# Performance work log

Measured on AMD Instinct MI355X. Metric: run time of the kernel, lower is better.

Reference implementation:

```python
"""Hybrid decoder trunk, YOCO-style dual path, DEPTH layers over all positions.

Layers 0..N_A-1 (self path): short gated convolution mixer + squared-ReLU MLP.
After the last short-conv layer (including its MLP and post-norm) the MLA key/value
side (compressed latent c_kv, its RMSNorm, per-head up-projected k_nope / v and the
decoupled rotary key k_pe) is computed ONCE and shared by all later MLA layers.
Layers N_A..DEPTH-1 (cross path): multi-head latent attention (own query-side
low-rank projections and output projection) + squared-ReLU MLP.
Every sub-layer uses DeepNorm post-normalisation x <- LN(alpha*x + f(x)).

Inputs: x (BATCH, SEQ, D_MODEL) float32 plus learned parameters.
Output: (BATCH, SEQ, D_MODEL).
"""
import jax, jax.numpy as jnp
from jax import lax

D_MODEL = 2048
BATCH = 4
SEQ = 2048
DEPTH = 4

N_A = DEPTH // 2
N_B = DEPTH - N_A
D_FF = 4 * D_MODEL
CONV_WIDTH = 3
N_HEADS = 16
QK_NOPE = 128
QK_ROPE = 64
V_HEAD = 128
Q_LORA = 512
KV_LORA = 512
ROPE_THETA = 10000.0
Q_BLOCK = 128
ALPHA = (2 * DEPTH) ** 0.25
BETA = (8 * DEPTH) ** -0.25
LN_EPS = 1e-5
RMS_EPS = 1e-6


def layer_norm(x, g, b):
    xf = x.astype(jnp.float32)
    mu = jnp.mean(xf, axis=-1, keepdims=True)
    var = jnp.mean(jnp.square(xf - mu), axis=-1, keepdims=True)
    y = (xf - mu) * lax.rsqrt(var + LN_EPS) * g.astype(jnp.float32) + b.astype(jnp.float32)
    return y.astype(x.dtype)


def rms_norm(x, g):
    xf = x.astype(jnp.float32)
    y = xf * lax.rsqrt(jnp.mean(jnp.square(xf), axis=-1, keepdims=True) + RMS_EPS)
    return (y * g.astype(jnp.float32)).astype(x.dtype)


def rope_tables(seq, dim):
    inv = 1.0 / (ROPE_THETA ** (jnp.arange(0, dim, 2, dtype=jnp.float32) / dim))
    ang = jnp.arange(seq, dtype=jnp.float32)[:, None] * inv[None, :]
    return jnp.cos(ang), jnp.sin(ang)


def apply_rope(x, cos, sin):
    xf = x.astype(jnp.float32)
    half = xf.shape[-1] // 2
    x1, x2 = xf[..., :half], xf[..., half:]
    out = jnp.concatenate([x1 * cos - x2 * sin, x2 * cos + x1 * sin], axis=-1)
    return out.astype(x.dtype)


def short_conv_mixer(x, w_in, conv_w, w_out):
    bcu = x @ w_in
    gate_b, gate_c, u = jnp.split(bcu, 3, axis=-1)
    v = gate_c * u
    y = lax.conv_general_dilated(
        v, conv_w[:, None, :].astype(v.dtype),
        window_strides=(1,), padding=[(CONV_WIDTH - 1, 0)],
        dimension_numbers=("NWC", "WIO", "NWC"), feature_group_count=v.shape[-1])
    return (gate_b * y) @ w_out


def shared_latent_kv(h, w_dkv, kv_norm_g, w_ukv, cos, sin):
    bsz, seq, _ = h.shape
    ckv = h @ w_dkv
    c = rms_norm(ckv[..., :KV_LORA], kv_norm_g)
    k_pe = apply_rope(ckv[..., KV_LORA:], cos, sin)
    kv = (c @ w_ukv).reshape(bsz, seq, N_HEADS, QK_NOPE + V_HEAD)
    return kv[..., :QK_NOPE], k_pe, kv[..., QK_NOPE:]


def mla_mixer(x, w_dq, q_norm_g, w_uq, w_o, k_nope, k_pe, v, cos, sin):
    bsz, seq, _ = x.shape
    q = (rms_norm(x @ w_dq, q_norm_g) @ w_uq).reshape(bsz, seq, N_HEADS, QK_NOPE + QK_ROPE)
    q_nope = q[..., :QK_NOPE]
    q_pe = apply_rope(q[..., QK_NOPE:], cos[:, None, :], sin[:, None, :])
    nb = seq // Q_BLOCK
    scale = (QK_NOPE + QK_ROPE) ** -0.5
    k_pos = jnp.arange(seq)

    def to_blocks(t):
        return jnp.moveaxis(t.reshape(bsz, nb, Q_BLOCK, *t.shape[2:]), 1, 0)

    def attend_block(args):
        qn, qp, blk = args
        s = (jnp.einsum("bqhd,bkhd->bhqk", qn, k_nope)
             + jnp.einsum("bqhr,bkr->bhqk", qp, k_pe)).astype(jnp.float32) * scale
        q_pos = blk * Q_BLOCK + jnp.arange(Q_BLOCK)
        mask = k_pos[None, :] <= q_pos[:, None]
        s = jnp.where(mask[None, None], s, -jnp.inf)
        p = jax.nn.softmax(s, axis=-1).astype(v.dtype)
        return jnp.einsum("bhqk,bkhd->bqhd", p, v)

    o = lax.map(attend_block, (to_blocks(q_nope), to_blocks(q_pe), jnp.arange(nb)))
    o = jnp.moveaxis(o, 0, 1).reshape(bsz, seq, N_HEADS * V_HEAD)
    return o @ w_o


def sq_relu_mlp(x, w1, w2):
    return jnp.square(jax.nn.relu(x @ w1)) @ w2


def setup_inputs(seed: int = 0) -> dict:
    key = jax.random.key(seed)
    ks = jax.random.split(key, 16)
    f32 = jnp.float32

    def dense(k, shape, fan_in, scale=1.0):
        return jax.random.normal(k, shape, f32) * (scale * fan_in ** -0.5)

    return {
        "x": jax.random.normal(ks[0], (BATCH, SEQ, D_MODEL), f32),
        "ln_g": 1.0 + 0.02 * jax.random.normal(ks[1], (DEPTH, 2, D_MODEL), f32),
        "ln_b": 0.02 * jax.random.normal(ks[2], (DEPTH, 2, D_MODEL), f32),
        "conv_w_in": dense(ks[3], (N_A, D_MODEL, 3 * D_MODEL), D_MODEL),
        "conv_w": dense(ks[4], (N_A, CONV_WIDTH, D_MODEL), CONV_WIDTH),
        "conv_w_out": dense(ks[5], (N_A, D_MODEL, D_MODEL), D_MODEL, BETA),
        "kv_w_dkv": dense(ks[6], (D_MODEL, KV_LORA + QK_ROPE), D_MODEL),
        "kv_norm_g": 1.0 + 0.02 * jax.random.normal(ks[7], (KV_LORA,), f32),
        "kv_w_ukv": dense(ks[8], (KV_LORA, N_HEADS * (QK_NOPE + V_HEAD)), KV_LORA),
        "mla_w_dq": dense(ks[9], (N_B, D_MODEL, Q_LORA), D_MODEL),
        "mla_q_norm_g": 1.0 + 0.02 * jax.random.normal(ks[10], (N_B, Q_LORA), f32),
        "mla_w_uq": dense(ks[11], (N_B, Q_LORA, N_HEADS * (QK_NOPE + QK_ROPE)), Q_LORA),
        "mla_w_o": dense(ks[12], (N_B, N_HEADS * V_HEAD, D_MODEL), N_HEADS * V_HEAD, BETA),
        "mlp_w1": dense(ks[13], (DEPTH, D_MODEL, D_FF), D_MODEL),
        "mlp_w2": dense(ks[14], (DEPTH, D_FF, D_MODEL), D_FF, BETA),
    }


def reference(x, ln_g, ln_b, conv_w_in, conv_w, conv_w_out, kv_w_dkv, kv_norm_g,
              kv_w_ukv, mla_w_dq, mla_q_norm_g, mla_w_uq, mla_w_o, mlp_w1, mlp_w2):
    cos, sin = rope_tables(x.shape[1], QK_ROPE)
    h = x
    k_nope = k_pe = v = None
    for layer in range(DEPTH):
        if layer < N_A:
            mix = short_conv_mixer(h, conv_w_in[layer], conv_w[layer], conv_w_out[layer])
        else:
            if layer == N_A:
                k_nope, k_pe, v = shared_latent_kv(h, kv_w_dkv, kv_norm_g, kv_w_ukv, cos, sin)
            j = layer - N_A
            mix = mla_mixer(h, mla_w_dq[j], mla_q_norm_g[j], mla_w_uq[j], mla_w_o[j],
                            k_nope, k_pe, v, cos, sin)
        h = layer_norm(ALPHA * h + mix, ln_g[layer, 0], ln_b[layer, 0])
        h = layer_norm(ALPHA * h + sq_relu_mlp(h, mlp_w1[layer], mlp_w2[layer]),
                       ln_g[layer, 1], ln_b[layer, 1])
    return h
```

## Files before the change

### kernel.hip

```cpp
#include <hip/hip_runtime.h>
#include <hip/hip_cooperative_groups.h>
#include <cstdio>
#include <cstring>
namespace cg = cooperative_groups;

#define LAS __attribute__((address_space(3)))
typedef unsigned short bf16_t;
typedef short bf16x8 __attribute__((ext_vector_type(8)));
typedef float f32x2 __attribute__((ext_vector_type(2)));
typedef float f32x4 __attribute__((ext_vector_type(4)));
typedef float f32x16 __attribute__((ext_vector_type(16)));
typedef unsigned u32x4 __attribute__((ext_vector_type(4)));
typedef unsigned u32x2 __attribute__((ext_vector_type(2)));
typedef __bf16 bf16v2 __attribute__((ext_vector_type(2)));

constexpr int T_TOK = 8192, DM = 2048, DFF = 8192, SEQ = 2048;
constexpr float ALPHA = 1.6817928305074290f;
constexpr float LN_EPS = 1e-5f, RMS_EPS = 1e-6f;
constexpr float QSCALE = 0.07216878364870323f * 1.4426950408889634f;
constexpr int NJOBS = 24;
constexpr int DYN_LDS = 131072 + 16;
#ifndef PH_MASK
#define PH_MASK 0xff
#endif
#ifndef DUP_MASK
#define DUP_MASK 0
#endif
#ifndef DUP_EPI
#define DUP_EPI 0xff
#endif
#ifndef EPI_MASK
#define EPI_MASK 0xff
#endif

__device__ __forceinline__ unsigned pk_bf16(float lo, float hi) {
    bf16v2 v = __builtin_convertvector((f32x2){lo, hi}, bf16v2);
    return __builtin_bit_cast(unsigned, v);
}
__device__ __forceinline__ float bf_lo(unsigned w) { return __uint_as_float(w << 16); }
__device__ __forceinline__ float bf_hi(unsigned w) { return __uint_as_float(w & 0xffff0000u); }

namespace pg8 {
constexpr int BM = 256, BK = 64, HALF = 128, HTB = HALF * BK * 2, STAGE_BYTES = 8 * HTB, NXCD = 8, WGM = 8;
__host__ __device__ __forceinline__ int lds_byte(int r, int c) { const int st = (r >> 4) * 2 + (c >> 5), rr = r & 15, cc = c & 31, ob = rr * 64 + cc * 2; return st * 1024 + (ob ^ (((ob >> 9) & 1) << 5)); }
__host__ __device__ __forceinline__ void stage_rc(int b, int& R, int& C) { const int st = b / 1024, sb = b % 1024, swz = sb ^ (((sb >> 9) & 1) << 5); R = (st >> 1) * 16 + swz / 64; C = (st & 1) * 32 + (swz % 64) / 2; }
__host__ __device__ __forceinline__ int perm32(int rho) { const int n = rho >> 4, i = rho & 15; return 8 * (i >> 2) + 4 * n + (i & 3); }

struct Unit { int pm, pn; };
struct Gemm { const bf16_t* A; const bf16_t* Bt; int M, N, K; };
struct StaticOrder {
    int nM, nN, nwg, G, c;
    __device__ void init(int M, int N, int G_, int c_) { nM = M / BM; nN = N / BM; nwg = nM * nN; G = G_; c = c_; }
    __device__ bool next(int i, Unit& u) const {
        const long L = (long)i * G + c; if (L >= nwg) return false;
        int wgid = (int)L; { const int q = nwg / NXCD, r = nwg % NXCD, xcd = wgid % NXCD, off = wgid / NXCD; wgid = (xcd < r ? xcd * (q + 1) : r * (q + 1) + (xcd - r) * q) + off; }
        const int nig = WGM * nN, gid = wgid / nig, fm = gid * WGM, gsz = (nM - fm) < WGM ? (nM - fm) : WGM;
        u.pm = fm + ((wgid % nig) % gsz); u.pn = (wgid % nig) / gsz; return true;
    }
};

template <class Epi, int K, int LDA = K, int ASPLIT = 0>
__device__ __forceinline__ void gemm_phase(LAS unsigned char* lds, const Gemm g, const StaticOrder& S, const Epi& E) {
    int tid = threadIdx.x; asm volatile("" : "+v"(tid));
    const int wid = __builtin_amdgcn_readfirstlane(tid >> 6), lane = tid & 63, wr = wid >> 2, wc = wid & 3, fr = lane & 15, fq = lane >> 4;
    constexpr int nt = K / BK;
    unsigned voffA[2], voffB[2];
#pragma unroll
    for (int i = 0; i < 2; ++i) { int R, C; stage_rc(tid * 16 + i * 8192, R, C); const int Rb = Epi::PERM ? ((R & ~31) + perm32(R & 31)) : R;
        voffA[i] = (unsigned)(R * LDA + C) * 2u; voffB[i] = (unsigned)(Rb * K + C) * 2u; }
    const size_t kstep = (size_t)(BK * 2);
    const size_t hstep = (size_t)HALF * K * 2;
    const size_t tstep = 2 * hstep;
    const size_t hstepA = (size_t)HALF * LDA * 2;
    const size_t tstepA = 2 * hstepA;
#define PG8_AOFF(u) ((size_t)(u).pm * tstepA + (ASPLIT ? (size_t)((u).pn / (ASPLIT ? ASPLIT : 1)) * K * 2 : (size_t)0))
    const unsigned ldsw = (unsigned)wid * 1024u;
    const int aoff = lds_byte(wr * 64 + fr, fq * 8), boff = lds_byte(wc * 32 + fr, fq * 8);
#define PG8_SA(b, h) (((b) * 2 + (h)) * HTB)
#define PG8_SB(b, h) ((4 + (b) * 2 + (h)) * HTB)
#define PG8_STAGE(bufoff, gbase, voff) do { _Pragma("unroll") for (int _i = 0; _i < 2; ++_i) \
        __builtin_amdgcn_global_load_lds((const unsigned*)((const char*)(gbase) + (voff)[_i]), (LAS unsigned*)(lds + (bufoff) + ldsw + _i * 8192), 16, 0, 0); } while (0)
#define PG8_LDA(dst, b, h) do { _Pragma("unroll") for (int m = 0; m < 4; ++m) _Pragma("unroll") for (int k = 0; k < 2; ++k) dst[m][k] = *(const LAS bf16x8*)(lds + PG8_SA(b, h) + aoff + m * 2048 + k * 1024); } while (0)
#define PG8_LDB(dst, b, h) do { _Pragma("unroll") for (int n = 0; n < 2; ++n) _Pragma("unroll") for (int k = 0; k < 2; ++k) dst[n][k] = *(const LAS bf16x8*)(lds + PG8_SB(b, h) + boff + n * 2048 + k * 1024); } while (0)
#define PG8_MMA(ai, bj, At, Bt) do { __builtin_amdgcn_s_setprio(1); _Pragma("unroll") for (int m = 0; m < 4; ++m) _Pragma("unroll") for (int n = 0; n < 2; ++n) _Pragma("unroll") for (int k = 0; k < 2; ++k) \
        acc[ai][bj][m][n] = __builtin_amdgcn_mfma_f32_16x16x32_bf16(Bt[n][k], At[m][k], acc[ai][bj][m][n], 0, 0, 0); __builtin_amdgcn_s_setprio(0); } while (0)
#define PG8_WAIT_V(n) asm volatile("s_waitcnt vmcnt(" #n ")" ::: "memory")
#define PG8_WAIT_L(n) asm volatile("s_waitcnt lgkmcnt(" #n ")" ::: "memory")
#define PG8_BAR __builtin_amdgcn_s_barrier()
#define PG8_SCHED __builtin_amdgcn_sched_barrier(0)
    Unit cur, nxt; int ui = 0;
    if (!S.next(0, cur)) return;
    f32x4 acc[2][2][4][2];
#pragma unroll
    for (int a = 0; a < 2; ++a)
#pragma unroll
        for (int b = 0; b < 2; ++b)
#pragma unroll
            for (int m = 0; m < 4; ++m)
#pragma unroll
                for (int n = 0; n < 2; ++n) acc[a][b][m][n] = (f32x4){0.f, 0.f, 0.f, 0.f};
    bf16x8 At[4][2], B0[2][2], B1[2][2];
    const char* cA = (const char*)g.A + PG8_AOFF(cur); const char* cB = (const char*)g.Bt + (size_t)cur.pn * tstep;
    PG8_STAGE(PG8_SB(0, 0), cB, voffB); PG8_STAGE(PG8_SA(0, 0), cA, voffA); PG8_STAGE(PG8_SB(0, 1), cB + hstep, voffB); PG8_STAGE(PG8_SA(0, 1), cA + hstepA, voffA);
    if (wr == 1) PG8_BAR;
    PG8_WAIT_V(4); PG8_BAR;
    PG8_STAGE(PG8_SB(1, 0), cB + kstep, voffB); PG8_STAGE(PG8_SA(1, 0), cA + kstep, voffA); PG8_STAGE(PG8_SB(1, 1), cB + hstep + kstep, voffB);
    PG8_WAIT_V(6); PG8_BAR;
    for (;;) {
        const bool has_next = S.next(ui + 1, nxt);
        const char* nA = has_next ? (const char*)g.A + PG8_AOFF(nxt) : cA; const char* nB = has_next ? (const char*)g.Bt + (size_t)nxt.pn * tstep : cB;
        for (int t = 0; t < nt; t += 2) {
            const bool last = (t == nt - 2);
            const char* a1 = cA + (size_t)(t + 1) * kstep;
            const char* a2 = last ? nA : cA + (size_t)(t + 2) * kstep; const char* b2 = last ? nB : cB + (size_t)(t + 2) * kstep;
            const char* a3 = a2 + kstep; const char* b3 = b2 + kstep;
            PG8_LDB(B0, 0, 0); PG8_SCHED; PG8_LDA(At, 0, 0); PG8_STAGE(PG8_SA(1, 1), a1 + hstepA, voffA);
            PG8_WAIT_L(8); PG8_BAR; PG8_WAIT_L(0); PG8_MMA(0, 0, At, B0); PG8_BAR; PG8_SCHED;
            PG8_LDB(B1, 0, 1); PG8_STAGE(PG8_SB(0, 0), b2, voffB);
            PG8_BAR; PG8_WAIT_L(0); PG8_MMA(0, 1, At, B1); PG8_BAR;
            PG8_LDA(At, 0, 1); PG8_STAGE(PG8_SA(0, 0), a2, voffA);
            PG8_BAR; PG8_WAIT_L(0); PG8_MMA(1, 0, At, B0); PG8_BAR; PG8_SCHED;
            PG8_STAGE(PG8_SB(0, 1), b2 + hstep, voffB);
            PG8_WAIT_V(6); PG8_BAR; PG8_MMA(1, 1, At, B1); PG8_BAR;
            PG8_LDB(B0, 1, 0); PG8_SCHED; PG8_LDA(At, 1, 0); PG8_STAGE(PG8_SA(0, 1), a2 + hstepA, voffA);
            PG8_WAIT_L(8); PG8_BAR; PG8_WAIT_L(0); PG8_MMA(0, 0, At, B0); PG8_BAR; PG8_SCHED;
            PG8_LDB(B1, 1, 1); PG8_STAGE(PG8_SB(1, 0), b3, voffB);
            PG8_BAR; PG8_WAIT_L(0); PG8_MMA(0, 1, At, B1); PG8_BAR;
            PG8_LDA(At, 1, 1); PG8_STAGE(PG8_SA(1, 0), a3, voffA);
            PG8_BAR; PG8_WAIT_L(0); PG8_MMA(1, 0, At, B0); PG8_BAR; PG8_SCHED;
            PG8_STAGE(PG8_SB(1, 1), b3 + hstep, voffB);
            PG8_WAIT_V(6); PG8_BAR; PG8_MMA(1, 1, At, B1); PG8_BAR;
        }
        if constexpr (!Epi::AFTER_DRAIN) E(acc, cur, wr, wc, fr, fq);
        if (!has_next) break;
#pragma unroll
        for (int a = 0; a < 2; ++a)
#pragma unroll
            for (int b = 0; b < 2; ++b)
#pragma unroll
                for (int m = 0; m < 4; ++m)
#pragma unroll
                    for (int n = 0; n < 2; ++n) acc[a][b][m][n] = (f32x4){0.f, 0.f, 0.f, 0.f};
        cur = nxt; cA = nA; cB = nB; ++ui;
    }
    PG8_WAIT_V(0);
    if (wr == 0) PG8_BAR;
    PG8_BAR;
    if constexpr (Epi::AFTER_DRAIN) E.fused(acc, cur, wr, wc, fr, fq, lds, wid, lane);
#undef PG8_AOFF
#undef PG8_SA
#undef PG8_SB
#undef PG8_STAGE
#undef PG8_LDA
#undef PG8_LDB
#undef PG8_MMA
#undef PG8_WAIT_V
#undef PG8_WAIT_L
#undef PG8_BAR
#undef PG8_SCHED
}
}
using pg8::Unit;
typedef f32x4 AccT[2][2][4][2];

struct EpiWin {
    static constexpr int ID = 1;
    static constexpr bool PERM = true, AFTER_DRAIN = false;
    bf16_t* gb; bf16_t* vv;
    __device__ __forceinline__ void operator()(const AccT& acc, const Unit& u, int wr, int wc, int fr, int fq) const {
        const int row0 = u.pm * 256 + wr * 64 + fr, cb = wc * 32 + 8 * fq;
        if (u.pn < 8) {
#pragma unroll
            for (int ai = 0; ai < 2; ++ai)
#pragma unroll
                for (int m = 0; m < 4; ++m) { bf16_t* rowp = gb + (size_t)(row0 + ai * 128 + m * 16) * DM + u.pn * 256 + cb;
#pragma unroll
                    for (int bj = 0; bj < 2; ++bj) { const f32x4 v0 = acc[ai][bj][m][0], v1 = acc[ai][bj][m][1];
                        u32x4 w; w.x = pk_bf16(v0[0], v0[1]); w.y = pk_bf16(v0[2], v0[3]); w.z = pk_bf16(v1[0], v1[1]); w.w = pk_bf16(v1[2], v1[3]);
                        *(u32x4*)(rowp + bj * 128) = w; } }
        } else {
            const int j = u.pn - 8;
#pragma unroll
            for (int ai = 0; ai < 2; ++ai)
#pragma unroll
                for (int m = 0; m < 4; ++m) { bf16_t* rowp = vv + (size_t)(row0 + ai * 128 + m * 16) * DM + j * 128 + cb;
                    const f32x4 v0 = acc[ai][0][m][0] * acc[ai][1][m][0], v1 = acc[ai][0][m][1] * acc[ai][1][m][1];
                    u32x4 w; w.x = pk_bf16(v0[0], v0[1]); w.y = pk_bf16(v0[2], v0[3]); w.z = pk_bf16(v1[0], v1[1]); w.w = pk_bf16(v1[2], v1[3]);
                    *(u32x4*)rowp = w; }
        }
    }
};
struct EpiZ {
    static constexpr int ID = 2;
    static constexpr bool PERM = false, AFTER_DRAIN = false;
    const float* res; float* z;
    __device__ __forceinline__ void operator()(const AccT& acc, const Unit& u, int wr, int wc, int fr, int fq) const {
        const int row0 = u.pm * 256 + wr * 64 + fr, col0 = u.pn * 256 + wc * 32 + 4 * fq;
#pragma unroll
        for (int ai = 0; ai < 2; ++ai)
#pragma unroll
            for (int m = 0; m < 4; ++m) { const size_t off = (size_t)(row0 + ai * 128 + m * 16) * DM + col0;
#pragma unroll
                for (int bj = 0; bj < 2; ++bj)
#pragma unroll
                    for (int n = 0; n < 2; ++n) { const f32x4 r = *(const f32x4*)(res + off + bj * 128 + n * 16);
                        *(f32x4*)(z + off + bj * 128 + n * 16) = r * ALPHA + acc[ai][bj][m][n]; }
                asm volatile("" ::: "memory"); }
    }
};
struct EpiRelu2 {
    static constexpr int ID = 4;
    static constexpr bool PERM = true, AFTER_DRAIN = false;
    bf16_t* o;
    __device__ __forceinline__ void operator()(const AccT& acc, const Unit& u, int wr, int wc, int fr, int fq) const {
        const int row0 = u.pm * 256 + wr * 64 + fr, col0 = u.pn * 256 + wc * 32 + 8 * fq;
#pragma unroll
        for (int ai = 0; ai < 2; ++ai)
#pragma unroll
            for (int m = 0; m < 4; ++m) { bf16_t* rowp = o + (size_t)(row0 + ai * 128 + m * 16) * DFF + col0;
#pragma unroll
                for (int bj = 0; bj < 2; ++bj) { f32x4 v0 = acc[ai][bj][m][0], v1 = acc[ai][bj][m][1];
#pragma unroll
                    for (int e = 0; e < 4; ++e) { const float a = fmaxf(v0[e], 0.f), b = fmaxf(v1[e], 0.f); v0[e] = a * a; v1[e] = b * b; }
                    u32x4 w; w.x = pk_bf16(v0[0], v0[1]); w.y = pk_bf16(v0[2], v0[3]); w.z = pk_bf16(v1[0], v1[1]); w.w = pk_bf16(v1[2], v1[3]);
                    *(u32x4*)(rowp + bj * 128) = w; } }
    }
};
template <int ldc> struct EpiF32 {
    static constexpr int ID = 8;
    static constexpr bool PERM = false, AFTER_DRAIN = false;
    float* C;
    __device__ __forceinline__ void operator()(const AccT& acc, const Unit& u, int wr, int wc, int fr, int fq) const {
        const int row0 = u.pm * 256 + wr * 64 + fr, col0 = u.pn * 256 + wc * 32 + 4 * fq;
#pragma unroll
        for (int ai = 0; ai < 2; ++ai)
#pragma unroll
            for (int m = 0; m < 4; ++m) { float* rowp = C + (size_t)(row0 + ai * 128 + m * 16) * ldc + col0;
#pragma unroll
                for (int bj = 0; bj < 2; ++bj)
#pragma unroll
                    for (int n = 0; n < 2; ++n) *(f32x4*)(rowp + bj * 128 + n * 16) = acc[ai][bj][m][n]; }
    }
};
template <int ldc> struct EpiBf16 {
    static constexpr int ID = 16;
    static constexpr bool PERM = true, AFTER_DRAIN = false;
    bf16_t* o;
    __device__ __forceinline__ void operator()(const AccT& acc, const Unit& u, int wr, int wc, int fr, int fq) const {
        const int row0 = u.pm * 256 + wr * 64 + fr, col0 = u.pn * 256 + wc * 32 + 8 * fq;
#pragma unroll
        for (int ai = 0; ai < 2; ++ai)
#pragma unroll
            for (int m = 0; m < 4; ++m) { bf16_t* rowp = o + (size_t)(row0 + ai * 128 + m * 16) * ldc + col0;
#pragma unroll
                for (int bj = 0; bj < 2; ++bj) { const f32x4 v0 = acc[ai][bj][m][0], v1 = acc[ai][bj][m][1];
                    u32x4 w; w.x = pk_bf16(v0[0], v0[1]); w.y = pk_bf16(v0[2], v0[3]); w.z = pk_bf16(v1[0], v1[1]); w.w = pk_bf16(v1[2], v1[3]);
                    *(u32x4*)(rowp + bj * 128) = w; } }
    }
};
struct EpiQ {
    static constexpr int ID = 32;
    static constexpr bool PERM = true, AFTER_DRAIN = false;
    bf16_t* o; const float* cosT; const float* sinT;
    __device__ __forceinline__ void operator()(const AccT& acc, const Unit& u, int wr, int wc, int fr, int fq) const {
        const int row0 = u.pm * 256 + wr * 64 + fr, col0 = u.pn * 256 + wc * 32 + 8 * fq;
        if (u.pn < 8) {
#pragma unroll
            for (int ai = 0; ai < 2; ++ai)
#pragma unroll
                for (int m = 0; m < 4; ++m) { bf16_t* rowp = o + (size_t)(row0 + ai * 128 + m * 16) * 3072 + col0;
#pragma unroll
                    for (int bj = 0; bj < 2; ++bj) { const f32x4 v0 = acc[ai][bj][m][0] * QSCALE, v1 = acc[ai][bj][m][1] * QSCALE;
// ... 257 lines not shown
        const float mu = wave_sum(s) * (1.0f / DM);
        float q = 0.f;
#pragma unroll
        for (int i = 0; i < 8; ++i) { const f32x4 d = v[i] - mu; q += (d[0] * d[0] + d[1] * d[1]) + (d[2] * d[2] + d[3] * d[3]); }
        const float rstd = rsqrtf(wave_sum(q) * (1.0f / DM) + LN_EPS);
#pragma unroll
        for (int i = 0; i < 8; ++i) { const int col = 4 * lane + 256 * i; const f32x4 gv = *(const f32x4*)(g + col), bv = *(const f32x4*)(b + col);
            const f32x4 y = (v[i] - mu) * rstd * gv + bv;
            if (hout) *(f32x4*)(hout + (size_t)row * DM + col) = y;
            if (hb) { u32x2 w; w.x = pk_bf16(y[0], y[1]); w.y = pk_bf16(y[2], y[3]); *(u32x2*)(hb + (size_t)row * DM + col) = w; } }
    }
}

__device__ __forceinline__ void conv_phase(const bf16_t* gb, const bf16_t* vv, const float* cw, bf16_t* out) {
    int tid = threadIdx.x; asm volatile("" : "+v"(tid));
    const int cgp = tid & 255, rr = tid >> 8;
    float w0[8], w1[8], w2[8];
#pragma unroll
    for (int e = 0; e < 8; ++e) { w0[e] = cw[cgp * 8 + e]; w1[e] = cw[DM + cgp * 8 + e]; w2[e] = cw[2 * DM + cgp * 8 + e]; }
    for (int it = blockIdx.x; it < T_TOK / 32; it += gridDim.x) {
        const int t0 = it * 32 + rr * 16;
        float p2[8], p1[8];
        if ((t0 & (SEQ - 1)) == 0) {
#pragma unroll
            for (int e = 0; e < 8; ++e) { p2[e] = 0.f; p1[e] = 0.f; }
        } else {
            const u32x4 a = *(const u32x4*)(vv + (size_t)(t0 - 2) * DM + cgp * 8), b = *(const u32x4*)(vv + (size_t)(t0 - 1) * DM + cgp * 8);
#pragma unroll
            for (int e = 0; e < 4; ++e) { p2[2 * e] = bf_lo(a[e]); p2[2 * e + 1] = bf_hi(a[e]); p1[2 * e] = bf_lo(b[e]); p1[2 * e + 1] = bf_hi(b[e]); }
        }
#pragma unroll 1
        for (int tb = t0; tb < t0 + 16; tb += 8) {
            u32x4 cc[8], gq[8];
#pragma unroll
            for (int rr = 0; rr < 8; ++rr) { cc[rr] = *(const u32x4*)(vv + (size_t)(tb + rr) * DM + cgp * 8); gq[rr] = *(const u32x4*)(gb + (size_t)(tb + rr) * DM + cgp * 8); }
            asm volatile("" : "+v"(cc[0]), "+v"(cc[1]), "+v"(cc[2]), "+v"(cc[3]), "+v"(cc[4]), "+v"(cc[5]), "+v"(cc[6]), "+v"(cc[7]),
                              "+v"(gq[0]), "+v"(gq[1]), "+v"(gq[2]), "+v"(gq[3]), "+v"(gq[4]), "+v"(gq[5]), "+v"(gq[6]), "+v"(gq[7]));
#pragma unroll
            for (int rr = 0; rr < 8; ++rr) {
                float cur[8], gv[8], y[8];
#pragma unroll
                for (int e = 0; e < 4; ++e) { cur[2 * e] = bf_lo(cc[rr][e]); cur[2 * e + 1] = bf_hi(cc[rr][e]); gv[2 * e] = bf_lo(gq[rr][e]); gv[2 * e + 1] = bf_hi(gq[rr][e]); }
#pragma unroll
                for (int e = 0; e < 8; ++e) { y[e] = gv[e] * (w0[e] * p2[e] + w1[e] * p1[e] + w2[e] * cur[e]); p2[e] = p1[e]; p1[e] = cur[e]; }
                u32x4 w; w.x = pk_bf16(y[0], y[1]); w.y = pk_bf16(y[2], y[3]); w.z = pk_bf16(y[4], y[5]); w.w = pk_bf16(y[6], y[7]);
                *(u32x4*)(out + (size_t)(tb + rr) * DM + cgp * 8) = w;
            }
        }
    }
}

__device__ __forceinline__ void norm_phase(const float* src, int pitch, bool has_kv, const float* qg, const float* kvg,
                                           bf16_t* cqn, bf16_t* ckv, bf16_t* kpe, const float* cosT, const float* sinT) {
    (void)has_kv;
    int tid = threadIdx.x; asm volatile("" : "+v"(tid));
    const int wid = tid >> 6, lane = tid & 63, l32 = lane & 31;
    const int rstride = (int)gridDim.x * 8;
    const f32x4 gqa = *(const f32x4*)(qg + 8 * lane), gqb = *(const f32x4*)(qg + 8 * lane + 4), gka = *(const f32x4*)(kvg + 8 * lane), gkb = *(const f32x4*)(kvg + 8 * lane + 4);
    for (int base = blockIdx.x * 8 + wid; base < T_TOK; base += 4 * rstride) {
        f32x4 qa[4], qb[4], ka[4], kb[4]; float x1[4], x2[4], cs[4], sn[4];
#pragma unroll
        for (int u = 0; u < 4; ++u) { int row = base + u * rstride; if (row >= T_TOK) row = base; const float* sr = src + (size_t)row * pitch;
            qa[u] = *(const f32x4*)(sr + 8 * lane); qb[u] = *(const f32x4*)(sr + 8 * lane + 4); ka[u] = *(const f32x4*)(sr + 512 + 8 * lane); kb[u] = *(const f32x4*)(sr + 512 + 8 * lane + 4);
            x1[u] = sr[1024 + l32]; x2[u] = sr[1056 + l32]; const int pos = row & (SEQ - 1); cs[u] = cosT[pos * 32 + l32]; sn[u] = sinT[pos * 32 + l32]; }
        asm volatile("" : "+v"(qa[0]), "+v"(qa[1]), "+v"(qa[2]), "+v"(qa[3]), "+v"(qb[0]), "+v"(qb[1]), "+v"(qb[2]), "+v"(qb[3]),
                          "+v"(ka[0]), "+v"(ka[1]), "+v"(ka[2]), "+v"(ka[3]), "+v"(kb[0]), "+v"(kb[1]), "+v"(kb[2]), "+v"(kb[3]));
        float sq[4], sk[4];
#pragma unroll
        for (int u = 0; u < 4; ++u) { const f32x4 a = qa[u], b = qb[u], c = ka[u], d = kb[u];
            sq[u] = (a[0] * a[0] + a[1] * a[1]) + (a[2] * a[2] + a[3] * a[3]) + (b[0] * b[0] + b[1] * b[1]) + (b[2] * b[2] + b[3] * b[3]);
            sk[u] = (c[0] * c[0] + c[1] * c[1]) + (c[2] * c[2] + c[3] * c[3]) + (d[0] * d[0] + d[1] * d[1]) + (d[2] * d[2] + d[3] * d[3]); }
#pragma unroll
        for (int o = 32; o >= 1; o >>= 1) {
#pragma unroll
            for (int u = 0; u < 4; ++u) { sq[u] += __shfl_xor(sq[u], o); sk[u] += __shfl_xor(sk[u], o); } }
#pragma unroll
        for (int u = 0; u < 4; ++u) { const int row = base + u * rstride; if (row < T_TOK) {
            const float rq = rsqrtf(sq[u] * (1.0f / 512.0f) + RMS_EPS), rk = rsqrtf(sk[u] * (1.0f / 512.0f) + RMS_EPS);
            const f32x4 ya = qa[u] * rq * gqa, yb = qb[u] * rq * gqb, za = ka[u] * rk * gka, zb = kb[u] * rk * gkb;
            u32x4 w; w.x = pk_bf16(ya[0], ya[1]); w.y = pk_bf16(ya[2], ya[3]); w.z = pk_bf16(yb[0], yb[1]); w.w = pk_bf16(yb[2], yb[3]);
            *(u32x4*)(cqn + (size_t)row * 512 + 8 * lane) = w;
            u32x4 w2; w2.x = pk_bf16(za[0], za[1]); w2.y = pk_bf16(za[2], za[3]); w2.z = pk_bf16(zb[0], zb[1]); w2.w = pk_bf16(zb[2], zb[3]);
            *(u32x4*)(ckv + (size_t)row * 512 + 8 * lane) = w2;
            if (lane < 32) {
                const float o1 = x1[u] * cs[u] - x2[u] * sn[u], o2 = x2[u] * cs[u] + x1[u] * sn[u];
                const int pp = 8 * (lane >> 2) + (lane & 3);
                kpe[(size_t)row * 64 + pp] = (bf16_t)(pk_bf16(o1, 0.f) & 0xffffu);
                kpe[(size_t)row * 64 + pp + 4] = (bf16_t)(pk_bf16(o2, 0.f) & 0xffffu);
            } } }
    }
}

__device__ __forceinline__ void norm_phase_split(const bf16_t* part, const float* qg, bf16_t* cqn) {
    int tid = threadIdx.x; asm volatile("" : "+v"(tid));
    const int wid = tid >> 6, lane = tid & 63;
    const int rstride = (int)gridDim.x * 8;
    const f32x4 ga = *(const f32x4*)(qg + 8 * lane), gb2 = *(const f32x4*)(qg + 8 * lane + 4);
    for (int base = blockIdx.x * 8 + wid; base < T_TOK; base += 4 * rstride) {
        u32x4 pw[4][4];
#pragma unroll
        for (int u = 0; u < 4; ++u) { int row = base + u * rstride; if (row >= T_TOK) row = base; const bf16_t* sr = part + (size_t)row * 2048 + 8 * lane;
#pragma unroll
            for (int sp = 0; sp < 4; ++sp) pw[u][sp] = *(const u32x4*)(sr + sp * 512); }
        asm volatile("" : "+v"(pw[0][0]), "+v"(pw[0][1]), "+v"(pw[0][2]), "+v"(pw[0][3]), "+v"(pw[1][0]), "+v"(pw[1][1]), "+v"(pw[1][2]), "+v"(pw[1][3]),
                          "+v"(pw[2][0]), "+v"(pw[2][1]), "+v"(pw[2][2]), "+v"(pw[2][3]), "+v"(pw[3][0]), "+v"(pw[3][1]), "+v"(pw[3][2]), "+v"(pw[3][3]));
        float x[4][8], ss[4];
#pragma unroll
        for (int u = 0; u < 4; ++u) {
#pragma unroll
            for (int e = 0; e < 8; ++e) x[u][e] = 0.f;
#pragma unroll
            for (int sp = 0; sp < 4; ++sp)
#pragma unroll
                for (int e = 0; e < 4; ++e) { x[u][2 * e] += bf_lo(pw[u][sp][e]); x[u][2 * e + 1] += bf_hi(pw[u][sp][e]); }
            ss[u] = 0.f;
#pragma unroll
            for (int e = 0; e < 8; ++e) ss[u] += x[u][e] * x[u][e]; }
#pragma unroll
        for (int o = 32; o >= 1; o >>= 1) {
#pragma unroll
            for (int u = 0; u < 4; ++u) ss[u] += __shfl_xor(ss[u], o); }
#pragma unroll
        for (int u = 0; u < 4; ++u) { const int row = base + u * rstride; if (row < T_TOK) {
            const float rr = rsqrtf(ss[u] * (1.0f / 512.0f) + RMS_EPS);
            u32x4 w; w.x = pk_bf16(x[u][0] * rr * ga[0], x[u][1] * rr * ga[1]); w.y = pk_bf16(x[u][2] * rr * ga[2], x[u][3] * rr * ga[3]);
            w.z = pk_bf16(x[u][4] * rr * gb2[0], x[u][5] * rr * gb2[1]); w.w = pk_bf16(x[u][6] * rr * gb2[2], x[u][7] * rr * gb2[3]);
            *(u32x4*)(cqn + (size_t)row * 512 + 8 * lane) = w; } }
    }
}

constexpr int KROWB = 400, VROWB = 136, KBUF = 64 * KROWB, ABUF = KBUF + 128 * VROWB;
__device__ __forceinline__ void attn_block(LAS unsigned char* lds, const bf16_t* q, const bf16_t* kn, const bf16_t* kpe, const bf16_t* vt,
                                           bf16_t* o, int b, int h, int qb) {
    int tid = threadIdx.x; asm volatile("" : "+v"(tid));
    const int wid = __builtin_amdgcn_readfirstlane(tid >> 6), lane = tid & 63, r = lane & 31, hh = lane >> 5;
    const int q0 = qb * 256, qw0 = q0 + wid * 32;
    const int nt = (q0 + 256) >> 6;
    const size_t tokb = (size_t)b * SEQ;
    bf16x8 qf[12];
    { const bf16_t* qrow = q + (tokb + qw0 + r) * 3072;
#pragma unroll
      for (int ks = 0; ks < 8; ++ks) qf[ks] = *(const bf16x8*)(qrow + h * 128 + ks * 16 + hh * 8);
#pragma unroll
      for (int ks = 8; ks < 12; ++ks) qf[ks] = *(const bf16x8*)(qrow + 2048 + h * 64 + (ks - 8) * 16 + hh * 8); }
    f32x16 oacc[4];
#pragma unroll
    for (int d = 0; d < 4; ++d)
#pragma unroll
        for (int i = 0; i < 16; ++i) oacc[d][i] = 0.f;
    float mrun = -1e30f, lrun = 0.f;
    const bf16_t* knb = kn + tokb * DM + h * 128; const bf16_t* peb = kpe + tokb * 64; const bf16_t* vtb = vt + (size_t)h * 128 * T_TOK + tokb;
    const unsigned koff = (unsigned)((tid >> 4) * DM + (tid & 15) * 8), kdst = (unsigned)((tid >> 4) * KROWB + (tid & 15) * 16);
    const unsigned peoff = (unsigned)((tid >> 3) * 64 + (tid & 7) * 8), pedst = (unsigned)((tid >> 3) * KROWB + 256 + (tid & 7) * 16);
    const unsigned voff = (unsigned)((tid >> 3) * T_TOK + (tid & 7) * 8), vdst = (unsigned)(KBUF + (tid >> 3) * VROWB + (tid & 7) * 16);
    u32x4 kr[3], vr[2];
#define ATT_LOAD(t) do { const bf16_t* kt_ = knb + (size_t)(t) * 64 * DM; kr[0] = *(const u32x4*)(kt_ + koff); kr[1] = *(const u32x4*)(kt_ + koff + 32 * DM); \
        kr[2] = *(const u32x4*)(peb + (size_t)(t) * 64 * 64 + peoff); const bf16_t* vt_ = vtb + (size_t)(t) * 64; vr[0] = *(const u32x4*)(vt_ + voff); vr[1] = *(const u32x4*)(vt_ + voff + 64 * T_TOK); } while (0)
#define ATT_WRITE(bf_) do { LAS unsigned char* b_ = lds + (bf_) * ABUF; *(LAS u32x4*)(b_ + kdst) = kr[0]; *(LAS u32x4*)(b_ + kdst + 32 * KROWB) = kr[1]; *(LAS u32x4*)(b_ + pedst) = kr[2]; \
        _Pragma("unroll") for (int i = 0; i < 2; ++i) { *(LAS u32x2*)(b_ + vdst + i * 64 * VROWB) = (u32x2){vr[i].x, vr[i].y}; *(LAS u32x2*)(b_ + vdst + i * 64 * VROWB + 8) = (u32x2){vr[i].z, vr[i].w}; } } while (0)
    ATT_LOAD(0); ATT_WRITE(0);
    __builtin_amdgcn_s_waitcnt(0x0F70);
    __syncthreads();
    const int qrow = qw0 + r;
    for (int t = 0; t < nt; ++t) {
        const int buf = t & 1, kbase = t * 64;
        if (t + 1 < nt) ATT_LOAD(t + 1);
        if (kbase <= qw0 + 31) {
            LAS unsigned char* kb = lds + buf * ABUF; LAS unsigned char* vb = kb + KBUF;
            f32x16 s0, s1;
#pragma unroll
            for (int i = 0; i < 16; ++i) { s0[i] = 0.f; s1[i] = 0.f; }
            bf16x8 kf[3][4];
#define ATT_LDK(bufi, g) do { _Pragma("unroll") for (int ksl = 0; ksl < 2; ++ksl) { \
                kf[bufi][2 * ksl] = *(const LAS bf16x8*)(kb + r * KROWB + (((g) * 2 + ksl) * 16 + hh * 8) * 2); \
                kf[bufi][2 * ksl + 1] = *(const LAS bf16x8*)(kb + (32 + r) * KROWB + (((g) * 2 + ksl) * 16 + hh * 8) * 2); } } while (0)
            ATT_LDK(0, 0); ATT_LDK(1, 1);
            __builtin_amdgcn_sched_barrier(0);
#pragma unroll
            for (int g = 0; g < 6; ++g) {
                if (g + 2 < 6) ATT_LDK((g + 2) % 3, g + 2);
// ... 82 lines not shown
    cg::grid_group grid = cg::this_grid();
    if (p.cg_flag) grid.sync();
    volatile LAS unsigned* xst = (volatile LAS unsigned*)(lds + 131072);
    if (threadIdx.x == 0) { xst[0] = 0u; xst[1] = 0u; xst[2] = 0u; xst[3] = 0u; }
    __syncthreads();
    const XcdBarrier xb = xcd_barrier_post(p.bar, xst);
#define GSYNC() xcd_barrier(xb)

    if constexpr (PH_MASK & 1) convert_phase(p, lds);
    if constexpr (DUP_MASK & 1) { __syncthreads(); convert_phase(p, lds); }
    GSYNC();

    const float* res = p.x;
#pragma unroll 1
    for (int layer = 0; layer < 4; ++layer) {
        const float* g0 = p.ln_g + (size_t)(layer * 2) * DM; const float* b0 = p.ln_b + (size_t)(layer * 2) * DM;
        const float* g1 = g0 + DM; const float* b1 = b0 + DM;
        const bf16_t* mixA; const bf16_t* mixW;
        if (layer < 2) {
            run_gemm<T_TOK, 6144, DM>(lds, p.hb, p.win + (size_t)layer * 6144 * DM, EpiWin{p.gb, p.vv});
            GSYNC();
            if constexpr (DUP_MASK & 32) conv_phase(p.gb, p.vv, p.conv_w + (size_t)layer * 3 * DM, p.gg);
            if constexpr (PH_MASK & 4) conv_phase(p.gb, p.vv, p.conv_w + (size_t)layer * 3 * DM, p.gg);
            GSYNC();
            mixA = p.gg; mixW = p.wout + (size_t)layer * DM * DM;
        } else {
            const int j = layer - 2;
            if (j == 0) {
                run_gemm<T_TOK, 1280, DM>(lds, p.hb, p.wdqkv, EpiF32<1280>{p.cqkv});
                GSYNC();
                if constexpr (PH_MASK & 32) norm_phase(p.cqkv, 1280, true, p.q_norm_g, p.kv_norm_g, p.cqn, p.ckv, p.kpe, p.cosT, p.sinT);
                GSYNC();
                run_gemm<T_TOK, DM, 512>(lds, p.ckv, p.wk, EpiBf16<DM>{p.kn});
                run_gemm<DM, T_TOK, 512>(lds, p.wv, p.ckv, EpiBf16<T_TOK>{p.vt});
            } else {
                {
                  pg8::Gemm g{p.hb, p.wdq3, T_TOK, 2048, 512}; pg8::StaticOrder S; S.init(T_TOK, 2048, (int)gridDim.x, (int)blockIdx.x);
                  pg8::gemm_phase<EpiBf16<2048>, 512, DM, 2>(lds, g, S, EpiBf16<2048>{(bf16_t*)p.cqkv}); }
                GSYNC();
                norm_phase_split((const bf16_t*)p.cqkv, p.q_norm_g + 512, p.cqn);
                GSYNC();
            }
            run_gemm<T_TOK, 3072, 512>(lds, p.cqn, p.wuq + (size_t)j * 3072 * 512, EpiQ{p.qb, p.cosT, p.sinT});
            GSYNC();
            if constexpr (PH_MASK & 2) attn_phase(lds, p.qb, p.kn, p.kpe, p.vt, p.ob);
            if constexpr (DUP_MASK & 2) { for (int rep = 0; rep < 2; ++rep) { __syncthreads(); attn_phase(lds, p.qb, p.kn, p.kpe, p.vt, p.ob); } }
            GSYNC();
            mixA = p.ob; mixW = p.wo + (size_t)j * DM * DM;
        }
        run_gemm<T_TOK, DM, DM>(lds, mixA, mixW, EpiZLn{p.hb, g0, b0, (float*)nullptr, p.hb, p.xbuf + (size_t)(layer * 2) * T_TOK * 8, p.lncnt + (layer * 2) * 32 * 64});
        GSYNC();
        run_gemm<T_TOK, DFF, DM>(lds, p.hb, p.w1 + (size_t)layer * DFF * DM, EpiRelu2{p.a1});
        GSYNC();
        run_gemm<T_TOK, DM, DFF>(lds, p.a1, p.w2 + (size_t)layer * DM * DFF, EpiZLn{p.hb, g1, b1, layer < 3 ? (float*)nullptr : p.out, p.hb, p.xbuf + (size_t)(layer * 2 + 1) * T_TOK * 8, p.lncnt + (layer * 2 + 1) * 32 * 64});
        GSYNC();
        res = p.ha;
        if constexpr (DUP_MASK & 16) { GSYNC(); GSYNC(); GSYNC(); GSYNC(); GSYNC(); }
    }
}

extern "C" void kernel_launch(void* const* d_in, const int* in_sizes, int n_in, void* d_out, int out_size, void* d_ws, size_t ws_size, hipStream_t stream) {
    (void)in_sizes; (void)n_in; (void)out_size; (void)ws_size;
    static int grid_blocks = 0;
    if (!grid_blocks) {
        hipFuncSetAttribute((const void*)yoco_megakernel, hipFuncAttributeMaxDynamicSharedMemorySize, DYN_LDS);
        int dev = 0, cus = 0, per_cu = 0;
        hipGetDevice(&dev);
        hipDeviceGetAttribute(&cus, hipDeviceAttributeMultiprocessorCount, dev);
        hipOccupancyMaxActiveBlocksPerMultiprocessor(&per_cu, yoco_megakernel, 512, DYN_LDS);
        if (per_cu < 1) per_cu = 1;
        if (per_cu > 1) per_cu = 1;
        grid_blocks = 256;
        (void)cus;
    }
    const float* x = (const float*)d_in[0];
    const float* ln_g = (const float*)d_in[1];
    const float* ln_b = (const float*)d_in[2];
    const float* conv_w_in = (const float*)d_in[3];
    const float* conv_w = (const float*)d_in[4];
    const float* conv_w_out = (const float*)d_in[5];
    const float* kv_w_dkv = (const float*)d_in[6];
    const float* kv_norm_g = (const float*)d_in[7];
    const float* kv_w_ukv = (const float*)d_in[8];
    const float* mla_w_dq = (const float*)d_in[9];
    const float* mla_q_norm_g = (const float*)d_in[10];
    const float* mla_w_uq = (const float*)d_in[11];
    const float* mla_w_o = (const float*)d_in[12];
    const float* mlp_w1 = (const float*)d_in[13];
    const float* mlp_w2 = (const float*)d_in[14];

    Params p;
    memset(&p, 0, sizeof(p));
    p.x = x; p.ln_g = ln_g; p.ln_b = ln_b; p.conv_w = conv_w; p.kv_norm_g = kv_norm_g; p.q_norm_g = mla_q_norm_g; p.out = (float*)d_out;
    size_t off = 0;
    auto alloc = [&](size_t bytes) { void* r = (char*)d_ws + off; off += (bytes + 255) & ~(size_t)255; return r; };
    p.win = (bf16_t*)alloc((size_t)2 * 6144 * DM * 2);
    p.wout = (bf16_t*)alloc((size_t)2 * DM * DM * 2);
    p.wdqkv = (bf16_t*)alloc((size_t)1280 * DM * 2);
    p.wdq3 = (bf16_t*)alloc((size_t)512 * DM * 2);
    p.wk = (bf16_t*)alloc((size_t)DM * 512 * 2);
    p.wv = (bf16_t*)alloc((size_t)DM * 512 * 2);
    p.wuq = (bf16_t*)alloc((size_t)2 * 3072 * 512 * 2);
    p.wo = (bf16_t*)alloc((size_t)2 * DM * DM * 2);
    p.w1 = (bf16_t*)alloc((size_t)4 * DFF * DM * 2);
    p.w2 = (bf16_t*)alloc((size_t)4 * DM * DFF * 2);
    p.hb = (bf16_t*)alloc((size_t)T_TOK * DM * 2);
    p.ha = (float*)alloc((size_t)T_TOK * DM * 4);
// ... 36 lines not shown
```

Measured before the change: 3.229 ms.

## Store MLP hidden activations in tiled 256x256 blocks and read them tiled in W2 GEMM

The squared-ReLU epilogue of the first MLP GEMM now writes each 256x256 output tile contiguously (tile-major layout) instead of row-major with a DFF pitch. The second MLP GEMM gets a new ATILE template mode whose A-operand addressing walks these contiguous tiles, so each k-step load reads from a compact 256-column block with a 256-element row pitch. This aims to improve DRAM/cache locality of the large intermediate-activation reads. The norm phases are also reverted to simpler one-row-per-iteration loops without the manual 4-row batching.

```diff
diff --git a/kernel.hip b/kernel.hip
--- a/kernel.hip
+++ b/kernel.hip
@@ -59,7 +59,7 @@
     }
 };
 
-template <class Epi, int K, int LDA = K, int ASPLIT = 0>
+template <class Epi, int K, int LDA = K, int ASPLIT = 0, int ATILE = 0>
 __device__ __forceinline__ void gemm_phase(LAS unsigned char* lds, const Gemm g, const StaticOrder& S, const Epi& E) {
     int tid = threadIdx.x; asm volatile("" : "+v"(tid));
     const int wid = __builtin_amdgcn_readfirstlane(tid >> 6), lane = tid & 63, wr = wid >> 2, wc = wid & 3, fr = lane & 15, fq = lane >> 4;
@@ -73,7 +73,8 @@
     const size_t tstep = 2 * hstep;
     const size_t hstepA = (size_t)HALF * LDA * 2;
     const size_t tstepA = 2 * hstepA;
-#define PG8_AOFF(u) ((size_t)(u).pm * tstepA + (ASPLIT ? (size_t)((u).pn / (ASPLIT ? ASPLIT : 1)) * K * 2 : (size_t)0))
+#define PG8_AOFF(u) (ATILE ? (size_t)(u).pm * ((size_t)(K / 256) * 131072) : ((size_t)(u).pm * tstepA + (ASPLIT ? (size_t)((u).pn / (ASPLIT ? ASPLIT : 1)) * K * 2 : (size_t)0)))
+#define PG8_AK(base, t_) ((base) + (ATILE ? (unsigned)((((t_) >> 2) << 17) | (((t_) & 3) << 7)) : (unsigned)((t_) * (BK * 2))))
     const unsigned ldsw = (unsigned)wid * 1024u;
     const int aoff = lds_byte(wr * 64 + fr, fq * 8), boff = lds_byte(wc * 32 + fr, fq * 8);
 #define PG8_SA(b, h) (((b) * 2 + (h)) * HTB)
@@ -111,8 +112,8 @@
         const char* nA = has_next ? (const char*)g.A + PG8_AOFF(nxt) : cA; const char* nB = has_next ? (const char*)g.Bt + (size_t)nxt.pn * tstep : cB;
         for (int t = 0; t < nt; t += 2) {
             const bool last = (t == nt - 2);
-            const char* a1 = cA + (size_t)(t + 1) * kstep;
-            const char* a2 = last ? nA : cA + (size_t)(t + 2) * kstep; const char* b2 = last ? nB : cB + (size_t)(t + 2) * kstep;
+            const char* a1 = PG8_AK(cA, t + 1);
+            const char* a2 = last ? nA : PG8_AK(cA, t + 2); const char* b2 = last ? nB : cB + (size_t)(t + 2) * kstep;
             const char* a3 = a2 + kstep; const char* b3 = b2 + kstep;
             PG8_LDB(B0, 0, 0); PG8_SCHED; PG8_LDA(At, 0, 0); PG8_STAGE(PG8_SA(1, 1), a1 + hstepA, voffA);
             PG8_WAIT_L(8); PG8_BAR; PG8_WAIT_L(0); PG8_MMA(0, 0, At, B0); PG8_BAR; PG8_SCHED;
@@ -148,6 +149,7 @@
     PG8_BAR;
     if constexpr (Epi::AFTER_DRAIN) E.fused(acc, cur, wr, wc, fr, fq, lds, wid, lane);
 #undef PG8_AOFF
+#undef PG8_AK
 #undef PG8_SA
 #undef PG8_SB
 #undef PG8_STAGE
@@ -217,7 +219,7 @@
 #pragma unroll
         for (int ai = 0; ai < 2; ++ai)
 #pragma unroll
-            for (int m = 0; m < 4; ++m) { bf16_t* rowp = o + (size_t)(row0 + ai * 128 + m * 16) * DFF + col0;
+            for (int m = 0; m < 4; ++m) { bf16_t* rowp = o + (size_t)(u.pm * 32 + u.pn) * 65536 + (unsigned)((wr * 64 + fr + ai * 128 + m * 16) * 256 + wc * 32 + 8 * fq);
 #pragma unroll
                 for (int bj = 0; bj < 2; ++bj) { f32x4 v0 = acc[ai][bj][m][0], v1 = acc[ai][bj][m][1];
 #pragma unroll
@@ -581,80 +583,62 @@
 
 __device__ __forceinline__ void norm_phase(const float* src, int pitch, bool has_kv, const float* qg, const float* kvg,
                                            bf16_t* cqn, bf16_t* ckv, bf16_t* kpe, const float* cosT, const float* sinT) {
-    (void)has_kv;
     int tid = threadIdx.x; asm volatile("" : "+v"(tid));
-    const int wid = tid >> 6, lane = tid & 63, l32 = lane & 31;
-    const int rstride = (int)gridDim.x * 8;
-    const f32x4 gqa = *(const f32x4*)(qg + 8 * lane), gqb = *(const f32x4*)(qg + 8 * lane + 4), gka = *(const f32x4*)(kvg + 8 * lane), gkb = *(const f32x4*)(kvg + 8 * lane + 4);
-    for (int base = blockIdx.x * 8 + wid; base < T_TOK; base += 4 * rstride) {
-        f32x4 qa[4], qb[4], ka[4], kb[4]; float x1[4], x2[4], cs[4], sn[4];
-#pragma unroll
-        for (int u = 0; u < 4; ++u) { int row = base + u * rstride; if (row >= T_TOK) row = base; const float* sr = src + (size_t)row * pitch;
-            qa[u] = *(const f32x4*)(sr + 8 * lane); qb[u] = *(const f32x4*)(sr + 8 * lane + 4); ka[u] = *(const f32x4*)(sr + 512 + 8 * lane); kb[u] = *(const f32x4*)(sr + 512 + 8 * lane + 4);
-            x1[u] = sr[1024 + l32]; x2[u] = sr[1056 + l32]; const int pos = row & (SEQ - 1); cs[u] = cosT[pos * 32 + l32]; sn[u] = sinT[pos * 32 + l32]; }
-        asm volatile("" : "+v"(qa[0]), "+v"(qa[1]), "+v"(qa[2]), "+v"(qa[3]), "+v"(qb[0]), "+v"(qb[1]), "+v"(qb[2]), "+v"(qb[3]),
-                          "+v"(ka[0]), "+v"(ka[1]), "+v"(ka[2]), "+v"(ka[3]), "+v"(kb[0]), "+v"(kb[1]), "+v"(kb[2]), "+v"(kb[3]));
-        float sq[4], sk[4];
-#pragma unroll
-        for (int u = 0; u < 4; ++u) { const f32x4 a = qa[u], b = qb[u], c = ka[u], d = kb[u];
-            sq[u] = (a[0] * a[0] + a[1] * a[1]) + (a[2] * a[2] + a[3] * a[3]) + (b[0] * b[0] + b[1] * b[1]) + (b[2] * b[2] + b[3] * b[3]);
-            sk[u] = (c[0] * c[0] + c[1] * c[1]) + (c[2] * c[2] + c[3] * c[3]) + (d[0] * d[0] + d[1] * d[1]) + (d[2] * d[2] + d[3] * d[3]); }
-#pragma unroll
-        for (int o = 32; o >= 1; o >>= 1) {
-#pragma unroll
-            for (int u = 0; u < 4; ++u) { sq[u] += __shfl_xor(sq[u], o); sk[u] += __shfl_xor(sk[u], o); } }
-#pragma unroll
-        for (int u = 0; u < 4; ++u) { const int row = base + u * rstride; if (row < T_TOK) {
-            const float rq = rsqrtf(sq[u] * (1.0f / 512.0f) + RMS_EPS), rk = rsqrtf(sk[u] * (1.0f / 512.0f) + RMS_EPS);
-            const f32x4 ya = qa[u] * rq * gqa, yb = qb[u] * rq * gqb, za = ka[u] * rk * gka, zb = kb[u] * rk * gkb;
+    const int wid = tid >> 6, lane = tid & 63;
+#pragma unroll 4
+    for (int row = blockIdx.x * 8 + wid; row < T_TOK; row += gridDim.x * 8) {
+        const float* sr = src + (size_t)row * pitch;
+        {
+            const f32x4 a = *(const f32x4*)(sr + 8 * lane), b = *(const f32x4*)(sr + 8 * lane + 4);
+            float s = (a[0] * a[0] + a[1] * a[1]) + (a[2] * a[2] + a[3] * a[3]) + (b[0] * b[0] + b[1] * b[1]) + (b[2] * b[2] + b[3] * b[3]);
+            const float r = rsqrtf(wave_sum(s) * (1.0f / 512.0f) + RMS_EPS);
+            const f32x4 ga = *(const f32x4*)(qg + 8 * lane), gb2 = *(const f32x4*)(qg + 8 * lane + 4);
+            const f32x4 ya = a * r * ga, yb = b * r * gb2;
             u32x4 w; w.x = pk_bf16(ya[0], ya[1]); w.y = pk_bf16(ya[2], ya[3]); w.z = pk_bf16(yb[0], yb[1]); w.w = pk_bf16(yb[2], yb[3]);
             *(u32x4*)(cqn + (size_t)row * 512 + 8 * lane) = w;
-            u32x4 w2; w2.x = pk_bf16(za[0], za[1]); w2.y = pk_bf16(za[2], za[3]); w2.z = pk_bf16(zb[0], zb[1]); w2.w = pk_bf16(zb[2], zb[3]);
-            *(u32x4*)(ckv + (size_t)row * 512 + 8 * lane) = w2;
+        }
+        if (has_kv) {
+            const f32x4 a = *(const f32x4*)(sr + 512 + 8 * lane), b = *(const f32x4*)(sr + 512 + 8 * lane + 4);
+            float s = (a[0] * a[0] + a[1] * a[1]) + (a[2] * a[2] + a[3] * a[3]) + (b[0] * b[0] + b[1] * b[1]) + (b[2] * b[2] + b[3] * b[3]);
+            const float r = rsqrtf(wave_sum(s) * (1.0f / 512.0f) + RMS_EPS);
+            const f32x4 ga = *(const f32x4*)(kvg + 8 * lane), gb2 = *(const f32x4*)(kvg + 8 * lane + 4);
+            const f32x4 ya = a * r * ga, yb = b * r * gb2;
+            u32x4 w; w.x = pk_bf16(ya[0], ya[1]); w.y = pk_bf16(ya[2], ya[3]); w.z = pk_bf16(yb[0], yb[1]); w.w = pk_bf16(yb[2], yb[3]);
+            *(u32x4*)(ckv + (size_t)row * 512 + 8 * lane) = w;
             if (lane < 32) {
-                const float o1 = x1[u] * cs[u] - x2[u] * sn[u], o2 = x2[u] * cs[u] + x1[u] * sn[u];
+                const int pos = row & (SEQ - 1);
+                const float x1 = sr[1024 + lane], x2 = sr[1024 + 32 + lane];
+                const float cs = cosT[pos * 32 + lane], sn = sinT[pos * 32 + lane];
+                const float o1 = x1 * cs - x2 * sn, o2 = x2 * cs + x1 * sn;
                 const int pp = 8 * (lane >> 2) + (lane & 3);
                 kpe[(size_t)row * 64 + pp] = (bf16_t)(pk_bf16(o1, 0.f) & 0xffffu);
                 kpe[(size_t)row * 64 + pp + 4] = (bf16_t)(pk_bf16(o2, 0.f) & 0xffffu);
-            } } }
+            }
+        }
     }
 }
 
 __device__ __forceinline__ void norm_phase_split(const bf16_t* part, const float* qg, bf16_t* cqn) {
     int tid = threadIdx.x; asm volatile("" : "+v"(tid));
     const int wid = tid >> 6, lane = tid & 63;
-    const int rstride = (int)gridDim.x * 8;
-    const f32x4 ga = *(const f32x4*)(qg + 8 * lane), gb2 = *(const f32x4*)(qg + 8 * lane + 4);
-    for (int base = blockIdx.x * 8 + wid; base < T_TOK; base += 4 * rstride) {
-        u32x4 pw[4][4];
-#pragma unroll
-        for (int u = 0; u < 4; ++u) { int row = base + u * rstride; if (row >= T_TOK) row = base; const bf16_t* sr = part + (size_t)row * 2048 + 8 * lane;
-#pragma unroll
-            for (int sp = 0; sp < 4; ++sp) pw[u][sp] = *(const u32x4*)(sr + sp * 512); }
-        asm volatile("" : "+v"(pw[0][0]), "+v"(pw[0][1]), "+v"(pw[0][2]), "+v"(pw[0][3]), "+v"(pw[1][0]), "+v"(pw[1][1]), "+v"(pw[1][2]), "+v"(pw[1][3]),
-                          "+v"(pw[2][0]), "+v"(pw[2][1]), "+v"(pw[2][2]), "+v"(pw[2][3]), "+v"(pw[3][0]), "+v"(pw[3][1]), "+v"(pw[3][2]), "+v"(pw[3][3]));
-        float x[4][8], ss[4];
-#pragma unroll
-        for (int u = 0; u < 4; ++u) {
-#pragma unroll
-            for (int e = 0; e < 8; ++e) x[u][e] = 0.f;
-#pragma unroll
-            for (int sp = 0; sp < 4; ++sp)
-#pragma unroll
-                for (int e = 0; e < 4; ++e) { x[u][2 * e] += bf_lo(pw[u][sp][e]); x[u][2 * e + 1] += bf_hi(pw[u][sp][e]); }
-            ss[u] = 0.f;
-#pragma unroll
-            for (int e = 0; e < 8; ++e) ss[u] += x[u][e] * x[u][e]; }
-#pragma unroll
-        for (int o = 32; o >= 1; o >>= 1) {
-#pragma unroll
-            for (int u = 0; u < 4; ++u) ss[u] += __shfl_xor(ss[u], o); }
-#pragma unroll
-        for (int u = 0; u < 4; ++u) { const int row = base + u * rstride; if (row < T_TOK) {
-            const float rr = rsqrtf(ss[u] * (1.0f / 512.0f) + RMS_EPS);
-            u32x4 w; w.x = pk_bf16(x[u][0] * rr * ga[0], x[u][1] * rr * ga[1]); w.y = pk_bf16(x[u][2] * rr * ga[2], x[u][3] * rr * ga[3]);
-            w.z = pk_bf16(x[u][4] * rr * gb2[0], x[u][5] * rr * gb2[1]); w.w = pk_bf16(x[u][6] * rr * gb2[2], x[u][7] * rr * gb2[3]);
-            *(u32x4*)(cqn + (size_t)row * 512 + 8 * lane) = w; } }
+#pragma unroll 4
+    for (int row = blockIdx.x * 8 + wid; row < T_TOK; row += gridDim.x * 8) {
+        const bf16_t* sr = part + (size_t)row * 2048 + 8 * lane;
+        float x[8];
+#pragma unroll
+        for (int e = 0; e < 8; ++e) x[e] = 0.f;
+#pragma unroll
+        for (int sp = 0; sp < 4; ++sp) { const u32x4 w = *(const u32x4*)(sr + sp * 512);
+#pragma unroll
+            for (int e = 0; e < 4; ++e) { x[2 * e] += bf_lo(w[e]); x[2 * e + 1] += bf_hi(w[e]); } }
+        float ss = 0.f;
+#pragma unroll
+        for (int e = 0; e < 8; ++e) ss += x[e] * x[e];
+        const float rr = rsqrtf(wave_sum(ss) * (1.0f / 512.0f) + RMS_EPS);
+        const f32x4 ga = *(const f32x4*)(qg + 8 * lane), gb2 = *(const f32x4*)(qg + 8 * lane + 4);
+        u32x4 w; w.x = pk_bf16(x[0] * rr * ga[0], x[1] * rr * ga[1]); w.y = pk_bf16(x[2] * rr * ga[2], x[3] * rr * ga[3]);
+        w.z = pk_bf16(x[4] * rr * gb2[0], x[5] * rr * gb2[1]); w.w = pk_bf16(x[6] * rr * gb2[2], x[7] * rr * gb2[3]);
+        *(u32x4*)(cqn + (size_t)row * 512 + 8 * lane) = w;
     }
 }
 
@@ -843,7 +827,8 @@
         GSYNC();
         run_gemm<T_TOK, DFF, DM>(lds, p.hb, p.w1 + (size_t)layer * DFF * DM, EpiRelu2{p.a1});
         GSYNC();
-        run_gemm<T_TOK, DM, DFF>(lds, p.a1, p.w2 + (size_t)layer * DM * DFF, EpiZLn{p.hb, g1, b1, layer < 3 ? (float*)nullptr : p.out, p.hb, p.xbuf + (size_t)(layer * 2 + 1) * T_TOK * 8, p.lncnt + (layer * 2 + 1) * 32 * 64});
+        { pg8::Gemm g{p.a1, p.w2 + (size_t)layer * DM * DFF, T_TOK, DM, DFF}; pg8::StaticOrder S; S.init(T_TOK, DM, (int)gridDim.x, (int)blockIdx.x);
+          pg8::gemm_phase<EpiZLn, DFF, 256, 0, 1>(lds, g, S, EpiZLn{p.hb, g1, b1, layer < 3 ? (float*)nullptr : p.out, p.hb, p.xbuf + (size_t)(layer * 2 + 1) * T_TOK * 8, p.lncnt + (layer * 2 + 1) * 32 * 64}); }
         GSYNC();
         res = p.ha;
         if constexpr (DUP_MASK & 16) { GSYNC(); GSYNC(); GSYNC(); GSYNC(); GSYNC(); }
```

Measured after the change: 3.203 ms (median of 2 runs). Within noise of the previous version (-0.8%).
